# Optimization experiments

Measured on AMD Instinct MI355X. Metric: run time of the kernel, lower is better.

The kernel has to match this reference:

```python
import math
import jax, jax.numpy as jnp
from jax import lax

D_MODEL = 1024
BATCH = 8
SEQ = 2048
DEPTH = 4

GRID_W = 64
CTX_LEN = 256

CHUNK = 128
GM_WIDTH = D_MODEL
GM_GROUPS = 8
GM_GROUP_DIM = GM_WIDTH // GM_GROUPS
DA_HEADS = 8
DA_HEAD_DIM = 64
DA_V_DIM = 2 * DA_HEAD_DIM
DA_QK_WIDTH = DA_HEADS * 2 * DA_HEAD_DIM
DA_V_WIDTH = DA_HEADS * DA_V_DIM
ATTN_BLOCK = 128
ROPE_BASE = 10000.0
RW_HEAD = 64
RW_WIDTH = D_MODEL
RW_HEADS = RW_WIDTH // RW_HEAD
DECAY_LORA = 64
AAA_LORA = 64
GATE_LORA = 160
N_BRANCH = 3
D_FF = ((8 * D_MODEL + 3 * 256 - 1) // (3 * 256)) * 256

RMS_EPS = 1e-6
GN_EPS = 64e-5

GM_COLS = 2 * GM_WIDTH
DA_COLS = 2 * DA_QK_WIDTH + DA_V_WIDTH
RW_COLS = 3 * RW_WIDTH + 2 * DECAY_LORA + 2 * AAA_LORA + GATE_LORA
GATE_COLS = N_BRANCH * D_MODEL
P_TOTAL = GM_COLS + DA_COLS + RW_COLS + GATE_COLS
P_SPLITS = [GM_COLS, GM_COLS + DA_COLS, GM_COLS + DA_COLS + RW_COLS]
RW_SPLITS = [RW_WIDTH, 2 * RW_WIDTH, 3 * RW_WIDTH, 3 * RW_WIDTH + 2 * DECAY_LORA,
             3 * RW_WIDTH + 2 * DECAY_LORA + 2 * AAA_LORA]


def rms_norm(x, g):
    xf = x.astype(jnp.float32)
    y = xf * lax.rsqrt(jnp.mean(xf * xf, axis=-1, keepdims=True) + RMS_EPS)
    return (y * g.astype(jnp.float32)).astype(x.dtype)


def axial_rope_tables(n_rows):
    row = jnp.repeat(jnp.arange(n_rows), GRID_W).astype(jnp.float32)
    col = jnp.tile(jnp.arange(GRID_W), n_rows).astype(jnp.float32)
    axis_dim = DA_HEAD_DIM // 2
    inv_freq = ROPE_BASE ** (-jnp.arange(0, axis_dim, 2, dtype=jnp.float32) / axis_dim)
    ang = jnp.concatenate([row[:, None] * inv_freq, col[:, None] * inv_freq], axis=-1)
    ang = jnp.concatenate([ang, ang], axis=-1)
    return jnp.cos(ang), jnp.sin(ang)


def apply_rope(t, cos, sin):
    half = DA_HEAD_DIM // 2
    rot = jnp.concatenate([-t[..., half:], t[..., :half]], axis=-1)
    cs = cos[None, :, None, None, :]
    sn = sin[None, :, None, None, :]
    return (t * cs + rot * sn).astype(t.dtype)


def centred_shift(p):
    prev = jnp.pad(p[:, :-1], ((0, 0), (1, 0), (0, 0)))
    nxt = jnp.pad(p[:, 1:], ((0, 0), (0, 1), (0, 0)))
    return 0.5 * (prev + nxt)


def chunk_gmlp(p_gm, v_g, w_s, b_s):
    B, T, _ = p_gm.shape
    u = jax.nn.gelu(p_gm[..., :GM_WIDTH], approximate=False)
    v = rms_norm(jax.nn.gelu(p_gm[..., GM_WIDTH:], approximate=False), v_g)
    v = v.reshape(B, T // CHUNK, CHUNK, GM_GROUPS, GM_GROUP_DIM)
    f = jnp.einsum('gts,bnsgc->bntgc', w_s, v) + b_s.T[None, None, :, :, None]
    return u * f.reshape(B, T, GM_WIDTH)


def qk_heads(p, g):
    return rms_norm(p.reshape(p.shape[0], p.shape[1], DA_HEADS, 2, DA_HEAD_DIM), g)


def diff_attend(q, k, v, lam):
    s = jnp.einsum('bqhcd,bkhcd->bhcqk', q, k).astype(jnp.float32) * (DA_HEAD_DIM ** -0.5)
    p = jax.nn.softmax(s, axis=-1)
    pd = (p[:, :, 0] - lam * p[:, :, 1]).astype(v.dtype)
    return jnp.einsum('bhqk,bkhe->bqhe', pd, v)


def diff_out(o, subln_g, lam_init):
    o = rms_norm(o, subln_g) * (1.0 - lam_init)
    return o.reshape(o.shape[0], o.shape[1], DA_V_WIDTH)


def rwkv_prep(p_rw, lp):
    B, T, _ = p_rw.shape
    z = p_rw + lp['rw_mu'] * (centred_shift(p_rw) - p_rw)
    zr, zk, zv, zw, za, zg = jnp.split(z, RW_SPLITS, axis=-1)
    zw = zw.reshape(B, T, 2, DECAY_LORA)
    za = za.reshape(B, T, 2, AAA_LORA)
    w_log = -jax.nn.softplus(-(lp['rw_w0'] + jnp.einsum('btdr,drc->btdc', jnp.tanh(zw), lp['rw_w2']))) - 0.5
    decay = jnp.exp(-jnp.exp(w_log.astype(jnp.float32)))
    a = jax.nn.sigmoid((lp['rw_a0'] + jnp.einsum('btdr,drc->btdc', za, lp['rw_a2'])).astype(jnp.float32))
    kk = (zk * lp['rw_kk']).astype(jnp.float32).reshape(B, T, RW_HEADS, RW_HEAD)
    kk = kk / jnp.maximum(jnp.sqrt(jnp.sum(kk * kk, axis=-1, keepdims=True)), 1e-12)
    kd = zk.astype(jnp.float32)[:, :, None, :] * (1.0 + (a - 1.0) * lp['rw_ka'].astype(jnp.float32))
    heads = lambda t: t.reshape(t.shape[:-1] + (RW_HEADS, RW_HEAD))
    return dict(r=heads(zr.astype(jnp.float32)), v=heads(zv.astype(jnp.float32)), kk=kk,
                decay=heads(decay), kd=heads(kd), a=heads(a), zg=zg)


def rwkv_scan(w, k, v, a_vec, b_vec, r, state0, reverse, with_outputs):
    xs = (w, k, v, a_vec, b_vec) + ((r,) if with_outputs else ())
    xs = tuple(jnp.moveaxis(t, 1, 0) for t in xs)

    def step(S, inp):
        w_t, k_t, v_t, a_t, b_t = inp[:5]
        sa = jnp.einsum('bhij,bhj->bhi', S, a_t)
        S = S * w_t[:, :, None, :] + sa[..., None] * b_t[:, :, None, :] + v_t[..., None] * k_t[:, :, None, :]
        y = jnp.einsum('bhij,bhj->bhi', S, inp[5]) if with_outputs else None
        return S, y

    S, ys = lax.scan(step, state0, xs, reverse=reverse)
    return S, (jnp.moveaxis(ys, 0, 1) if with_outputs else None)


def rwkv_run(pr, states0, with_outputs):
    finals, ys = [], []
    for d in range(2):
        S, y = rwkv_scan(pr['decay'][:, :, d], pr['kd'][:, :, d], pr['v'], -pr['kk'],
                         pr['kk'] * pr['a'][:, :, d], pr['r'], states0[d], d == 1, with_outputs)
        finals.append(S)
        ys.append(y)
    return finals, (ys[0] + ys[1] if with_outputs else None)


def rwkv_out(pr, y, lp, dtype):
    B, T = y.shape[0], y.shape[1]
    mean = jnp.mean(y, axis=-1, keepdims=True)
    var = jnp.mean(jnp.square(y - mean), axis=-1, keepdims=True)
    yn = ((y - mean) * lax.rsqrt(var + GN_EPS)).reshape(B, T, RW_WIDTH) * lp['rw_ln_w'] + lp['rw_ln_b']
    kd_sum = pr['kd'][:, :, 0] + pr['kd'][:, :, 1]
    bonus = jnp.sum(pr['r'] * kd_sum * lp['rw_rk'].astype(jnp.float32), axis=-1, keepdims=True) * pr['v']
    g = jax.nn.sigmoid(pr['zg']) @ lp['rw_g2']
    return ((yn + bonus.reshape(B, T, RW_WIDTH)) * g).astype(dtype)


def merge_branches(a, b, c, gate_p, lp):
    gates = jax.nn.sigmoid(gate_p).reshape(gate_p.shape[0], gate_p.shape[1], N_BRANCH, D_MODEL)
    m = (gates[:, :, 0] * (a @ lp['w_br_a']) + gates[:, :, 1] * (b @ lp['w_br_b'])
         + gates[:, :, 2] * (c @ lp['w_br_c']))
    return m @ lp['w_o']


def token_mixers(h_lat, h_ctx, lp, cos, sin, lam_init, ctx_out):
    B, T, _ = h_lat.shape
    gm_l, da_l, rw_l, gt_l = jnp.split(h_lat @ lp['w_in'], P_SPLITS, axis=-1)
    gm_c, da_c, rw_c, gt_c = jnp.split(h_ctx @ lp['w_in'], P_SPLITS, axis=-1)

    a_l = chunk_gmlp(gm_l, lp['gm_v_g'], lp['gm_ws'], lp['gm_bs'])

    q_l = apply_rope(qk_heads(da_l[..., :DA_QK_WIDTH], lp['da_q_g']), cos, sin)
    k_l = apply_rope(qk_heads(da_l[..., DA_QK_WIDTH:2 * DA_QK_WIDTH], lp['da_k_g']), cos, sin)
    v_l = da_l[..., 2 * DA_QK_WIDTH:].reshape(B, T, DA_HEADS, DA_V_DIM)
    k_c = qk_heads(da_c[..., DA_QK_WIDTH:2 * DA_QK_WIDTH], lp['da_k_g'])
    v_c = da_c[..., 2 * DA_QK_WIDTH:].reshape(B, -1, DA_HEADS, DA_V_DIM)
    lq1, lk1, lq2, lk2 = lp['da_lambda'].astype(jnp.float32)
    lam = jnp.exp(jnp.sum(lq1 * lk1)) - jnp.exp(jnp.sum(lq2 * lk2)) + lam_init
    k_all = jnp.concatenate([k_l, k_c], axis=1)
    v_all = jnp.concatenate([v_l, v_c], axis=1)
    n_blk = T // ATTN_BLOCK
    qb = jnp.moveaxis(q_l.reshape(B, n_blk, ATTN_BLOCK, DA_HEADS, 2, DA_HEAD_DIM), 1, 0)
    ob = lax.map(lambda qi: diff_attend(qi, k_all, v_all, lam), qb)
    o_l = jnp.moveaxis(ob, 0, 1).reshape(B, T, DA_HEADS, DA_V_DIM)
    b_l = diff_out(o_l, lp['da_subln_g'], lam_init)

    pr_c = rwkv_prep(rw_c, lp)
    zero = jnp.zeros((B, RW_HEADS, RW_HEAD, RW_HEAD), jnp.float32)
    states_c, y_c = rwkv_run(pr_c, (zero, zero), ctx_out)
    pr_l = rwkv_prep(rw_l, lp)
    _, y_l = rwkv_run(pr_l, states_c, True)
    c_l = rwkv_out(pr_l, y_l, lp, h_lat.dtype)

    out_l = merge_branches(a_l, b_l, c_l, gt_l, lp)
    if not ctx_out:
        return out_l, None

    a_c = chunk_gmlp(gm_c, lp['gm_v_g'], lp['gm_ws'], lp['gm_bs'])
    q_c = qk_heads(da_c[..., :DA_QK_WIDTH], lp['da_q_g'])
    b_c = diff_out(diff_attend(q_c, k_c, v_c, lam), lp['da_subln_g'], lam_init)
    c_c = rwkv_out(pr_c, y_c, lp, h_ctx.dtype)
    out_c = merge_branches(a_c, b_c, c_c, gt_c, lp)
    return out_l, out_c


def swiglu(h, wi, wo):
    gt, up = jnp.split(h @ wi, 2, axis=-1)
    return (jax.nn.silu(gt) * up) @ wo


def setup_inputs(seed: int = 0) -> dict:
    key = jax.random.key(seed)
    ks = iter(jax.random.split(key, 40))
    nrm = lambda shape, scale: jax.random.normal(next(ks), shape, jnp.float32) * scale
    uni = lambda shape, lo, hi: jax.random.uniform(next(ks), shape, jnp.float32, lo, hi)
    L, D = DEPTH, D_MODEL
    return {
        'x': nrm((BATCH, SEQ, D), 1.0),
        'c': nrm((BATCH, D), 1.0),
        'ctx': nrm((BATCH, CTX_LEN, D), 1.0),
        'c_ctx': nrm((D,), 1.0),
        'ada_w': nrm((L, D, 6 * D), D ** -0.5),
        'ada_b': nrm((L, 6 * D), 0.02),
        'norm1_g': 1.0 + nrm((L, D), 0.02),
        'norm2_g': 1.0 + nrm((L, D), 0.02),
        'w_in': nrm((L, D, P_TOTAL), D ** -0.5),
        'gm_v_g': 1.0 + nrm((L, GM_WIDTH), 0.02),
        'gm_ws': nrm((L, GM_GROUPS, CHUNK, CHUNK), CHUNK ** -0.5),
        'gm_bs': 1.0 + nrm((L, GM_GROUPS, CHUNK), 0.02),
        'da_q_g': 1.0 + nrm((L, DA_HEAD_DIM), 0.02),
        'da_k_g': 1.0 + nrm((L, DA_HEAD_DIM), 0.02),
        'da_lambda': nrm((L, 4, DA_HEAD_DIM), 0.1),
        'da_subln_g': 1.0 + nrm((L, DA_V_DIM), 0.02),
        'rw_mu': uni((L, RW_COLS), 0.0, 1.0),
        'rw_w0': uni((L, 2, RW_WIDTH), -5.0, 1.0),
        'rw_w2': nrm((L, 2, DECAY_LORA, RW_WIDTH), 0.1),
        'rw_a0': nrm((L, 2, RW_WIDTH), 0.1),
        'rw_a2': nrm((L, 2, AAA_LORA, RW_WIDTH), 0.5 * AAA_LORA ** -0.5),
        'rw_g2': nrm((L, GATE_LORA, RW_WIDTH), GATE_LORA ** -0.5),
        'rw_kk': 0.85 + nrm((L, RW_WIDTH), 0.02),
# ... rest of the reference not shown
```

## Files before the change

kernel.hip:

```cpp
#include <hip/hip_runtime.h>
#include <hip/hip_cooperative_groups.h>
#include <cstdio>
#include <cstdint>
namespace cg = cooperative_groups;
namespace pg8 {
#define PG8_LAS __attribute__((address_space(3)))
typedef unsigned short bf16_t;
typedef short bf16x8 __attribute__((ext_vector_type(8)));
typedef float f32x4 __attribute__((ext_vector_type(4)));
typedef unsigned u32x4 __attribute__((ext_vector_type(4)));
constexpr int BM = 256, BK = 64, HALF = 128, HTB = HALF * BK * 2  , STAGE_BYTES = 8 * HTB, NXCD = 8, WGM = 8;

__host__ __device__ __forceinline__ int lds_byte(int r, int c) { const int st = (r >> 4) * 2 + (c >> 5), rr = r & 15, cc = c & 31, ob = rr * 64 + cc * 2; return st * 1024 + (ob ^ (((ob >> 9) & 1) << 5)); }
__host__ __device__ __forceinline__ void stage_rc(int b, int& R, int& C) { const int st = b / 1024, sb = b % 1024, swz = sb ^ (((sb >> 9) & 1) << 5); R = (st >> 1) * 16 + swz / 64; C = (st & 1) * 32 + (swz % 64) / 2; }
__host__ __device__ __forceinline__ int perm32(int rho) { const int n = rho >> 4, i = rho & 15; return 8 * (i >> 2) + 4 * n + (i & 3); }

struct Unit { int pm, pn; };
struct Gemm { const bf16_t* A; const bf16_t* Bt; int M, N, K; };

struct StaticOrder {
    int nM, nN, nwg, G, c;
    __host__ __device__ void init(int M, int N, int G_, int c_) { nM = M / BM; nN = N / BM; nwg = nM * nN; G = G_; c = c_; }
    __host__ __device__ bool next(int i, Unit& u) const {
        const long L = (long)i * G + c; if (L >= nwg) return false;
// ... 440 lines not shown
        {
            const bf16_t* GUr = GU; float uu0[16], uu1[16], bb[16];
#pragma unroll
            for (int reg = 0; reg < 16; ++reg) {
                const int t = tt * 32 + (reg & 3) + 8 * (reg >> 2) + 4 * h; const size_t i0 = (R0 + t) * 1024 + g * 128 + chh * 64 + r;
                bb[reg] = bsp[g * 128 + t]; uu0[reg] = bf2f(GUr[i0]); uu1[reg] = bf2f(GUr[i0 + 32]);
            }
            asm volatile("" ::: "memory");
#pragma unroll
            for (int reg = 0; reg < 16; ++reg) {
                const int t = tt * 32 + (reg & 3) + 8 * (reg >> 2) + 4 * h; const size_t i0 = (R0 + t) * 1024 + g * 128 + chh * 64 + r;
                GU[i0] = f2bf(uu0[reg] * (acc0[reg] + bb[reg])); GU[i0 + 32] = f2bf(uu1[reg] * (acc1[reg] + bb[reg]));
            }
        }
        __syncthreads();
    }
}
__device__ __forceinline__ void qk_rows(CArgs& a, int l, int gw, int ngw, int lane) {
    bf16_t* Q = (bf16_t*)(a.ws + WS_Q); bf16_t* K = (bf16_t*)(a.ws + WS_K);
    const float* RC = (const float*)(a.ws + WS_ROPE); const float* RS = RC + 2048 * 32;
    const int part = lane & 3;
    float gq[16], gk[16];
    load16f(a.in[12] + l * 64 + 16 * part, gq); load16f(a.in[13] + l * 64 + 16 * part, gk);
    for (int row = gw; row < M; row += ngw) {
        float xq[16], xk[16], cs[16], sn[16];
        unpack16(Q + (size_t)row * 1024 + 16 * lane, xq); unpack16(K + (size_t)row * 1024 + 16 * lane, xk);
        const bool lat = row < ML;
        if (lat) { const int t = row & 2047; load16f(RC + t * 32 + 16 * (part & 1), cs); load16f(RS + t * 32 + 16 * (part & 1), sn); }
        float sq = 0.f, sk = 0.f;
#pragma unroll
        for (int j = 0; j < 16; ++j) { sq += xq[j] * xq[j]; sk += xk[j] * xk[j]; }
        const float rq = rsqrtf(quad_sum(sq) * (1.f / 64.f) + 1e-6f), rk = rsqrtf(quad_sum(sk) * (1.f / 64.f) + 1e-6f);
#pragma unroll
        for (int j = 0; j < 16; ++j) { xq[j] = xq[j] * rq * gq[j]; xk[j] = xk[j] * rk * gk[j]; }
        if (lat) {
            const float sgn = part < 2 ? -1.f : 1.f;
#pragma unroll
            for (int j = 0; j < 16; ++j) {
                const float pq = quad_xor2(xq[j]), pk = quad_xor2(xk[j]);
                xq[j] = xq[j] * cs[j] + sgn * pq * sn[j]; xk[j] = xk[j] * cs[j] + sgn * pk * sn[j];
            }
        }
#pragma unroll
        for (int j = 0; j < 16; ++j) xq[j] *= QSCALE;
        pack16(Q + (size_t)row * 1024 + 16 * lane, xq); pack16(K + (size_t)row * 1024 + 16 * lane, xk);
    }
}
__device__ __forceinline__ void lora_in_rows(CArgs& a, int l, int gw, int ngw, int lane) {
    const bf16_t* RW = (const bf16_t*)(a.ws + WS_RW); bf16_t* LW = (bf16_t*)(a.ws + WS_LIW); bf16_t* LA = (bf16_t*)(a.ws + WS_LIA); bf16_t* LG = (bf16_t*)(a.ws + WS_LIG);
    const float* mu = a.in[16] + l * 3488 + 3072;
    f32x4 m0 = {0.f, 0.f, 0.f, 0.f}, m1 = m0;
    if (lane < 52) { m0 = *(const f32x4*)(mu + 8 * lane); m1 = *(const f32x4*)(mu + 8 * lane + 4); }
    for (int row = gw; row < M; row += ngw) {
        int t, Tn; if (row < ML) { t = row & 2047; Tn = 2048; } else { t = (row - ML) & 255; Tn = 256; }
        const bool hp = t > 0, hn = t < Tn - 1;
        if (lane < 52) {
            const bf16_t* p = RW + (size_t)row * RWP + 3072 + 8 * lane;
            f32x4 x0, x1, p0 = {0.f, 0.f, 0.f, 0.f}, p1 = p0, n0 = p0, n1 = p0;
            unpack8(*(const u32x4*)p, x0, x1);
            if (hp) unpack8(*(const u32x4*)(p - RWP), p0, p1);
            if (hn) unpack8(*(const u32x4*)(p + RWP), n0, n1);
            f32x4 z0 = x0 + m0 * (0.5f * (p0 + n0) - x0), z1 = x1 + m1 * (0.5f * (p1 + n1) - x1);
            const int j = 8 * lane;
            if (j < 128) { z0 = (f32x4){tanhf(z0.x), tanhf(z0.y), tanhf(z0.z), tanhf(z0.w)}; z1 = (f32x4){tanhf(z1.x), tanhf(z1.y), tanhf(z1.z), tanhf(z1.w)}; *(u32x4*)(LW + (size_t)row * 128 + j) = pack8(z0, z1); }
            else if (j < 256) { *(u32x4*)(LA + (size_t)row * 128 + j - 128) = pack8(z0, z1); }
            else { *(u32x4*)(LG + (size_t)row * 256 + j - 256) = pack8(sig4(z0), sig4(z1)); }
        } else {
            unsigned z_ = 0u; asm volatile("" : "+v"(z_)); *(u32x4*)(LG + (size_t)row * 256 + 160 + (lane - 52) * 8) = (u32x4){z_, z_, z_, z_};
        }
    }
}

__device__ __forceinline__ void scan_unit(const TI ti, CArgs& a, int l, int u, bool ctx_out, unsigned char* ldsg) {
    const int tid = ti.tid, lane = tid & 63, w = tid >> 6;
    const int b = u >> 5, hh = (u >> 1) & 15, d = u & 1;
    const int si = tid >> 3, jq = tid & 7;
    LAS float* L = (LAS float*)ldsg;
    const bf16_t* RW = (const bf16_t*)(a.ws + WS_RW);
    const bf16_t* DEC = (const bf16_t*)(a.ws + (d ? WS_DEC1 : WS_GV));
    const bf16_t* AA = (const bf16_t*)(a.ws + (d ? WS_AA1 : WS_AA0));
    bf16_t* Y = (bf16_t*)(a.ws + (d ? WS_Y1 : WS_H));
    const int ch = hh * 64 + lane;
    const float* mu = a.in[16] + l * 3488;
    const float mur = mu[ch], muk = mu[1024 + ch], muv = mu[2048 + ch], kkg = a.in[22][l * 1024 + ch], kag = a.in[23][l * 1024 + ch];
    f32x4 S0 = {0.f, 0.f, 0.f, 0.f}, S1 = {0.f, 0.f, 0.f, 0.f};
    unsigned raw[4][9]; unsigned dcr[4], aar[4];
    constexpr int NC = 72;
#define SCAN_CHUNK(n, base, Tn, t0, wy) int base, Tn, t0; bool wy; { int ci; if ((n) < 8) { base = ML + b * 256; Tn = 256; ci = d ? 7 - (n) : (n); wy = ctx_out; } else { base = b * 2048; Tn = 2048; ci = d ? 71 - (n) : (n) - 8; wy = true; } t0 = ci * 32; }
#define SCAN_LOAD(n) do { SCAN_CHUNK(n, base_, Tn_, t0_, wy_); (void)wy_; _Pragma("unroll") for (int i4 = 0; i4 < 4; ++i4) { const int t = t0_ + w + 8 * i4; const size_t row = (size_t)(base_ + t); \
        const bf16_t* p = RW + row * RWP + ch; const bool hp = t > 0, hn = t < Tn_ - 1; \
        const int op_ = hp ? -RWP : 0, on_ = hn ? RWP : 0;     \
        _Pragma("unroll") for (int X = 0; X < 3; ++X) { raw[i4][3 * X + 0] = (unsigned)p[X * 1024 + op_]; raw[i4][3 * X + 1] = (unsigned)p[X * 1024]; raw[i4][3 * X + 2] = (unsigned)p[X * 1024 + on_]; } \
        dcr[i4] = (unsigned)DEC[row * 1024 + ch]; aar[i4] = (unsigned)AA[row * 1024 + ch]; } } while (0)
#define SCAN_STORE(n) do { LAS float* Bf = L + ((n) & 1) * 12288; SCAN_CHUNK(n, base_, Tn_, t0_, wy_); (void)wy_; (void)base_; _Pragma("unroll") for (int i4 = 0; i4 < 4; ++i4) { const int tk = w + 8 * i4; \
        const float mp_ = (t0_ + tk > 0) ? 0.5f : 0.f, mn_ = (t0_ + tk < Tn_ - 1) ? 0.5f : 0.f; \
        const float xr = bf2f(raw[i4][1]), xk = bf2f(raw[i4][4]), xv = bf2f(raw[i4][7]); \
        const float zr = xr + mur * ((mp_ * bf2f(raw[i4][0]) + mn_ * bf2f(raw[i4][2])) - xr); \
        const float zk = xk + muk * ((mp_ * bf2f(raw[i4][3]) + mn_ * bf2f(raw[i4][5])) - xk); \
        const float zv = xv + muv * ((mp_ * bf2f(raw[i4][6]) + mn_ * bf2f(raw[i4][8])) - xv); \
        const float kkv = zk * kkg; const float ssq = wave_sum(kkv * kkv); const float kkn = kkv / fmaxf(sqrtf(ssq), 1e-12f); \
        const float ad = bf2f(aar[i4]); const float wv_ = __expf(bf2f(dcr[i4])); const float kd = zk * (1.f + (ad - 1.f) * kag); \
        Bf[0 * 2048 + tk * 64 + lane] = wv_; Bf[1 * 2048 + tk * 64 + lane] = kd; Bf[2 * 2048 + tk * 64 + lane] = -kkn; \
        Bf[3 * 2048 + tk * 64 + lane] = kkn * ad; Bf[4 * 2048 + tk * 64 + lane] = zr; Bf[5 * 2048 + tk * 64 + lane] = zv; } } while (0)
    SCAN_LOAD(0); SCAN_STORE(0);
    __syncthreads();
    for (int n = 0; n < NC; ++n) {
        if (n + 1 < NC) SCAN_LOAD(n + 1);
        LAS const float* Bf = L + (n & 1) * 12288; LAS float* Yb = L + 24576 + (n & 1) * 2048;
#define STEP_LOAD(P, sidx) LAS const float* q##P = Bf + (sidx) * 64 + 8 * jq + hoff; \
            const f32x4 w0##P = *(LAS const f32x4*)(q##P), w1##P = *(LAS const f32x4*)(q##P + hdq), k0##P = *(LAS const f32x4*)(q##P + 2048), k1##P = *(LAS const f32x4*)(q##P + 2048 + hdq), \
                        a0##P = *(LAS const f32x4*)(q##P + 4096), a1##P = *(LAS const f32x4*)(q##P + 4096 + hdq), b0##P = *(LAS const f32x4*)(q##P + 6144), b1##P = *(LAS const f32x4*)(q##P + 6144 + hdq), \
                        r0##P = *(LAS const f32x4*)(q##P + 8192), r1##P = *(LAS const f32x4*)(q##P + 8192 + hdq); const float vi##P = Bf[5 * 2048 + (sidx) * 64 + si];
#define STEP_MATH(P, sidx) { const f32x4 ta = S0 * a0##P + S1 * a1##P; const float sa = dpp_sum8((ta.x + ta.y) + (ta.z + ta.w)); \
            S0 = S0 * w0##P + (sa * b0##P + vi##P * k0##P); S1 = S1 * w1##P + (sa * b1##P + vi##P * k1##P); \
            const f32x4 ty = S0 * r0##P + S1 * r1##P; const float y = dpp_sum8((ty.x + ty.y) + (ty.z + ty.w)); if (jq == 0) Yb[(sidx) * 64 + si] = y; }
        const int hoff = (si & 1) * 4, hdq = 4 - 2 * hoff;
        const int sdir = d ? -1 : 1; int sc = d ? 31 : 0;
        f32x4 cw0, cw1, ck0, ck1, ca0, ca1, cb0, cb1, cr0, cr1; float cvi;
        { STEP_LOAD(X, sc); cw0 = w0X; cw1 = w1X; ck0 = k0X; ck1 = k1X; ca0 = a0X; ca1 = a1X; cb0 = b0X; cb1 = b1X; cr0 = r0X; cr1 = r1X; cvi = viX; }
        for (int ss = 0; ss < 32; ss += 2) {
            const int s0i = sc, s1i = sc + sdir; int s2i = sc + 2 * sdir; s2i = (ss + 2 < 32) ? s2i : s1i;
            STEP_LOAD(B, s1i);
            { const f32x4 w0A = cw0, w1A = cw1, k0A = ck0, k1A = ck1, a0A = ca0, a1A = ca1, b0A = cb0, b1A = cb1, r0A = cr0, r1A = cr1; const float viA = cvi; STEP_MATH(A, s0i); }
            STEP_LOAD(C, s2i);
            STEP_MATH(B, s1i);
            cw0 = w0C; cw1 = w1C; ck0 = k0C; ck1 = k1C; ca0 = a0C; ca1 = a1C; cb0 = b0C; cb1 = b1C; cr0 = r0C; cr1 = r1C; cvi = viC;
            sc += 2 * sdir;
        }
#undef STEP_LOAD
#undef STEP_MATH
        if (n + 1 < NC) SCAN_STORE(n + 1);
        __syncthreads();
        {
            SCAN_CHUNK(n, base_, Tn_, t0_, wy_); (void)Tn_;
            if (wy_) {
#pragma unroll
                for (int i4 = 0; i4 < 4; ++i4) { const int tk = w + 8 * i4; Y[(size_t)(base_ + t0_ + tk) * 1024 + ch] = f2bf(Yb[tk * 64 + lane]); }
            }
        }
    }
    __syncthreads();
#undef SCAN_CHUNK
#undef SCAN_LOAD
#undef SCAN_STORE
}

__device__ __forceinline__ bf16x8 pk8f(float f0, float f1, float f2, float f3, float f4, float f5, float f6, float f7) {
    u32x4 p; p.x = pkbf(f0, f1); p.y = pkbf(f2, f3); p.z = pkbf(f4, f5); p.w = pkbf(f6, f7); return __builtin_bit_cast(bf16x8, p);
}
__device__ __forceinline__ void scan_unit_mfma(const TI ti, CArgs& a, int l, int u, bool ctx_out, unsigned char* ldsg) {
    const int tid = ti.tid, lane = tid & 63, w = __builtin_amdgcn_readfirstlane(tid >> 6);
    const int b = u >> 5, hh = (u >> 1) & 15, d = u & 1;
    LAS unsigned char* L = (LAS unsigned char*)ldsg;
    constexpr int NCH = 144, RING = 6, BUFB = 17664, O_AR = 0, O_BK = 4608, O_BKT = 9216, O_VTT = 14336, O_PC = 17408, O_NT = RING * BUFB;
#define SC2_CHUNK(C, base, Tn, cc, wy) int base, Tn, cc; bool wy; if ((C) < 16) { base = ML + b * 256; Tn = 256; cc = (C); wy = ctx_out; } else { base = b * 2048; Tn = 2048; cc = (C) - 16; wy = true; }
#define SC2_TOK(Tn, cc, t) (d ? (Tn) - 1 - (16 * (cc) + (t)) : 16 * (cc) + (t))
    if (w < 2) {
        const int it = w, r = lane & 31, h = lane >> 5;
        bf16_t* Y = (bf16_t*)(a.ws + (d ? WS_Y1 : WS_H));
        f32x16 ST0, ST1;
#pragma unroll
        for (int i = 0; i < 16; ++i) { ST0[i] = 0.f; ST1[i] = 0.f; }
        LAS float* NT = (LAS float*)(L + O_NT + it * 1024);
        const int thr = (r & 15) + (r >> 4);
        for (int n = 0; n < NCH + RING; ++n) {
            if (n >= RING) {
                const int C = n - RING;
                LAS const unsigned char* buf = L + (C % RING) * BUFB;
                f32x16 X;
#pragma unroll
                for (int i = 0; i < 16; ++i) X[i] = 0.f;
#pragma unroll
                for (int ks = 0; ks < 4; ++ks) {
                    const bf16x8 af = *(LAS const bf16x8*)(buf + O_BK + r * 144 + (16 * ks + 8 * h) * 2);
                    const bf16x8 bfr = *(LAS const bf16x8*)(buf + O_AR + r * 144 + (16 * ks + 8 * h) * 2);
                    X = MFMA32(af, bfr, X);
                }
#pragma unroll
                for (int rg = 0; rg < 16; ++rg) { const int s = (rg & 3) + 8 * ((rg >> 2) & 1) + 4 * h; X[rg] = (s < thr) ? X[rg] : 0.f; }
                if (r < 16) {
                    *(LAS f32x4*)(NT + r * 16 + 4 * h) = (f32x4){X[0], X[1], X[2], X[3]};
                    *(LAS f32x4*)(NT + r * 16 + 8 + 4 * h) = (f32x4){X[4], X[5], X[6], X[7]};
                }
                const bf16x8 xb0 = pk8f(X[0], X[1], X[2], X[3], X[4], X[5], X[6], X[7]);
                const bf16x8 xb1 = pk8f(X[8], X[9], X[10], X[11], X[12], X[13], X[14], X[15]);
                f32x16 Z;
#pragma unroll
                for (int i = 0; i < 16; ++i) Z[i] = 0.f;
#pragma unroll
                for (int jt = 0; jt < 2; ++jt) {
#pragma unroll
                    for (int s = 0; s < 2; ++s) {
                        LAS const unsigned char* ap = buf + O_AR + r * 144 + (32 * jt + 16 * s + 4 * h) * 2;
                        const s16x4 lo = *(LAS const s16x4*)ap, hi = *(LAS const s16x4*)(ap + 16);
                        const bf16x8 a2 = __builtin_shufflevector(lo, hi, 0, 1, 2, 3, 4, 5, 6, 7);
                        const bf16x8 stp = jt == 0 ? pk8f(ST0[8 * s], ST0[8 * s + 1], ST0[8 * s + 2], ST0[8 * s + 3], ST0[8 * s + 4], ST0[8 * s + 5], ST0[8 * s + 6], ST0[8 * s + 7])
                                                   : pk8f(ST1[8 * s], ST1[8 * s + 1], ST1[8 * s + 2], ST1[8 * s + 3], ST1[8 * s + 4], ST1[8 * s + 5], ST1[8 * s + 6], ST1[8 * s + 7]);
                        Z = MFMA32(a2, stp, Z);
                    }
                }
                LAS const unsigned char* vp = buf + O_VTT + (32 * it + r) * 48;
                {
                    const s16x4 lo = *(LAS const s16x4*)(vp + 8 * h), hi = *(LAS const s16x4*)(vp + 16 + 8 * h);
                    const bf16x8 vf = __builtin_shufflevector(lo, hi, 0, 1, 2, 3, 4, 5, 6, 7);
                    Z = MFMA32(xb1, vf, Z);
                }
                float o[8], g[16], uu[16];
#pragma unroll
                for (int q = 0; q < 8; ++q) o[q] = __shfl_xor(Z[q], 32);
#pragma unroll
                for (int e = 0; e < 4; ++e) {
                    g[e] = h ? o[e] : Z[e]; g[4 + e] = h ? Z[e] : o[e];
                    g[8 + e] = h ? o[4 + e] : Z[4 + e]; g[12 + e] = h ? Z[4 + e] : o[4 + e];
                }
                uu[0] = g[0];
#pragma unroll
                for (int t = 1; t < 16; ++t) {
                    float acc = g[t];
#pragma unroll
                    for (int s4 = 0; s4 < (t + 3) / 4; ++s4) {
                        const f32x4 nv = *(LAS const f32x4*)(NT + t * 16 + 4 * s4);
                        if (4 * s4 + 0 < t) acc = __builtin_fmaf(nv.x, uu[4 * s4 + 0], acc);
                        if (4 * s4 + 1 < t) acc = __builtin_fmaf(nv.y, uu[4 * s4 + 1], acc);
                        if (4 * s4 + 2 < t) acc = __builtin_fmaf(nv.z, uu[4 * s4 + 2], acc);
                        if (4 * s4 + 3 < t) acc = __builtin_fmaf(nv.w, uu[4 * s4 + 3], acc);
                    }
                    uu[t] = acc;
                }
                {
                    const bf16x8 uf = pk8f(h ? uu[4] : uu[0], h ? uu[5] : uu[1], h ? uu[6] : uu[2], h ? uu[7] : uu[3],
                                           h ? uu[12] : uu[8], h ? uu[13] : uu[9], h ? uu[14] : uu[10], h ? uu[15] : uu[11]);
                    Z = MFMA32(xb0, uf, Z);
                }
                {
                    SC2_CHUNK(C, base_, Tn_, cc_, wy_);
                    if (wy_) {
#pragma unroll
                        for (int q = 8; q < 16; ++q) {
                            const int t = (q & 3) + 8 * ((q >> 2) - 2) + 4 * h; const int tok = SC2_TOK(Tn_, cc_, t);
                            Y[(size_t)(base_ + tok) * 1024 + hh * 64 + 32 * it + r] = f2bf(Z[q]);
                        }
                    }
                }
                {
                    const bf16x8 un = pk8f(h ? uu[8] : uu[0], h ? uu[9] : uu[1], h ? uu[10] : uu[2], h ? uu[11] : uu[3],
                                           h ? uu[12] : uu[4], h ? uu[13] : uu[5], h ? uu[14] : uu[6], h ? uu[15] : uu[7]);
                    const bf16x8 vn = *(LAS const bf16x8*)(vp + 16 * h);
                    const bf16x8 a00 = *(LAS const bf16x8*)(buf + O_BKT + r * 80 + (8 * h) * 2), a01 = *(LAS const bf16x8*)(buf + O_BKT + r * 80 + (16 + 8 * h) * 2);
                    const bf16x8 a10 = *(LAS const bf16x8*)(buf + O_BKT + (32 + r) * 80 + (8 * h) * 2), a11 = *(LAS const bf16x8*)(buf + O_BKT + (32 + r) * 80 + (16 + 8 * h) * 2);
                    ST0 = MFMA32(a00, un, ST0); ST0 = MFMA32(a01, vn, ST0);
                    ST1 = MFMA32(a10, un, ST1); ST1 = MFMA32(a11, vn, ST1);
                    LAS const float* pc = (LAS const float*)(buf + O_PC);
#pragma unroll
                    for (int g4 = 0; g4 < 4; ++g4) {
                        const f32x4 p0 = *(LAS const f32x4*)(pc + 8 * g4 + 4 * h), p1 = *(LAS const f32x4*)(pc + 32 + 8 * g4 + 4 * h);
                        ST0[4 * g4] *= p0.x; ST0[4 * g4 + 1] *= p0.y; ST0[4 * g4 + 2] *= p0.z; ST0[4 * g4 + 3] *= p0.w;
                        ST1[4 * g4] *= p1.x; ST1[4 * g4 + 1] *= p1.y; ST1[4 * g4 + 2] *= p1.z; ST1[4 * g4 + 3] *= p1.w;
                    }
                }
            }
            __syncthreads();
        }
    } else {
        const int p = w - 2, ch = hh * 64 + lane;
        const bf16_t* RW = (const bf16_t*)(a.ws + WS_RW);
        const bf16_t* DEC = (const bf16_t*)(a.ws + (d ? WS_DEC1 : WS_GV));
        const bf16_t* AA = (const bf16_t*)(a.ws + (d ? WS_AA1 : WS_AA0));
        const float* mu = a.in[16] + l * 3488;
        const float mur = mu[ch], muk = mu[1024 + ch], muv = mu[2048 + ch], kkg = a.in[22][l * 1024 + ch], kag = a.in[23][l * 1024 + ch];
        LAS unsigned char* buf = L + p * BUFB;
        LAS bf16_t* AR = (LAS bf16_t*)(buf + O_AR); LAS bf16_t* BK = (LAS bf16_t*)(buf + O_BK); LAS bf16_t* BKT = (LAS bf16_t*)(buf + O_BKT); LAS bf16_t* VTT = (LAS bf16_t*)(buf + O_VTT);
        LAS float* PC = (LAS float*)(buf + O_PC);
        constexpr int NSTEP = (NCH / RING) * 4;
        unsigned nxt[4][11], cur[4][11];
#define SC2_LOAD(k) do { const int C_ = p + RING * ((k) >> 2); SC2_CHUNK(C_, base_, Tn_, cc_, wy_); (void)wy_; _Pragma("unroll") for (int i4 = 0; i4 < 4; ++i4) { \
            const int tok = SC2_TOK(Tn_, cc_, 4 * ((k) & 3) + i4); const size_t row = (size_t)(base_ + tok); const bf16_t* q_ = RW + row * RWP + ch; \
            const int op_ = tok > 0 ? -RWP : 0, on_ = tok < Tn_ - 1 ? RWP : 0; \
            _Pragma("unroll") for (int X = 0; X < 3; ++X) { nxt[i4][3 * X] = (unsigned)q_[X * 1024 + op_]; nxt[i4][3 * X + 1] = (unsigned)q_[X * 1024]; nxt[i4][3 * X + 2] = (unsigned)q_[X * 1024 + on_]; } \
            nxt[i4][9] = (unsigned)DEC[row * 1024 + ch]; nxt[i4][10] = (unsigned)AA[row * 1024 + ch]; } } while (0)
        SC2_LOAD(0);
        float Lsum = 0.f, ePprev = 1.f;
        for (int n = 0; n < NCH + RING; ++n) {
            const int e = n - p - 1;
            if (e >= 0 && (e % RING) < 4 && e / RING < NCH / RING) {
                const int k = 4 * (e / RING) + (e % RING);
#pragma unroll
                for (int i4 = 0; i4 < 4; ++i4)
#pragma unroll
                    for (int x = 0; x < 11; ++x) cur[i4][x] = nxt[i4][x];
                if (k + 1 < NSTEP) SC2_LOAD(k + 1);
                const int C_ = p + RING * (k >> 2); SC2_CHUNK(C_, base_, Tn_, cc_, wy_); (void)wy_; (void)base_;
#pragma unroll
                for (int i4 = 0; i4 < 4; ++i4) {
                    const int t = 4 * (k & 3) + i4; const int tok = SC2_TOK(Tn_, cc_, t);
                    if (t == 0) { Lsum = 0.f; ePprev = 1.f; }
                    const float mp_ = tok > 0 ? 0.5f : 0.f, mn_ = tok < Tn_ - 1 ? 0.5f : 0.f;
                    const float xr = bf2f(cur[i4][1]), xk = bf2f(cur[i4][4]), xv = bf2f(cur[i4][7]);
                    const float zr = xr + mur * ((mp_ * bf2f(cur[i4][0]) + mn_ * bf2f(cur[i4][2])) - xr);
                    const float zk = xk + muk * ((mp_ * bf2f(cur[i4][3]) + mn_ * bf2f(cur[i4][5])) - xk);
                    const float zv = xv + muv * ((mp_ * bf2f(cur[i4][6]) + mn_ * bf2f(cur[i4][8])) - xv);
                    const float kkv = zk * kkg; const float ssq = wave_sum(kkv * kkv); const float kkn = kkv / fmaxf(sqrtf(ssq), 1e-12f);
                    const float ad = bf2f(cur[i4][10]); const float kd = zk * (1.f + (ad - 1.f) * kag);
                    Lsum += bf2f(cur[i4][9]);
                    const float eP = __expf(Lsum), eI = __expf(-Lsum);
                    AR[t * 72 + lane] = f2bf(-kkn * ePprev); AR[(16 + t) * 72 + lane] = f2bf(zr * eP);
                    const bf16_t bt = f2bf(kkn * ad * eI), kt = f2bf(kd * eI);
                    BK[t * 72 + lane] = bt; BK[(16 + t) * 72 + lane] = kt;
                    BKT[lane * 40 + t] = bt; BKT[lane * 40 + 16 + t] = kt;
                    VTT[lane * 24 + t] = f2bf(zv);
                    if (t == 15) PC[lane] = eP;
                    ePprev = eP;
                }
            }
            __syncthreads();
        }
#undef SC2_LOAD
    }
    __syncthreads();
#undef SC2_CHUNK
#undef SC2_TOK
}

__device__ __forceinline__ void attn_unit(const TI ti, CArgs& a, int b, int hd, int qrow0, int st_lo, int st_hi, float mfix, float lam, float lam_init, const float* subg, unsigned char* ldsg) {
    const int tid = ti.tid, lane = tid & 63, w = tid >> 6, r = lane & 31, h = lane >> 5, qt = w >> 1, c = w & 1;
    bf16_t* Qb = (bf16_t*)(a.ws + WS_Q); const bf16_t* Kb = (const bf16_t*)(a.ws + WS_K); const bf16_t* Vb = (const bf16_t*)(a.ws + WS_V);
    LAS unsigned char* L = (LAS unsigned char*)ldsg;
    constexpr int KOFF = 0, VOFF = 17408, BUFB = 35840;
    bf16x8 qf[4];
    { const bf16_t* qp = Qb + (size_t)(qrow0 + qt * 32 + r) * 1024 + hd * 128 + c * 64 + 8 * h;
#pragma unroll
      for (int ks = 0; ks < 4; ++ks) qf[ks] = *(const bf16x8*)(qp + 16 * ks); }
    f32x16 O[4];
#pragma unroll
    for (int e = 0; e < 4; ++e)
#pragma unroll
        for (int i = 0; i < 16; ++i) O[e][i] = 0.f;
    float lsum = 0.f;
    u32x4 kreg[2], vreg[2];
#define ATT_KROW(kk) ((kk) < 2048 ? (size_t)(b * 2048 + (kk)) : (size_t)(ML + b * 256 + (kk) - 2048))
#define ATT_LOAD(st) do { _Pragma("unroll") for (int i = 0; i < 2; ++i) { const int p = tid + 512 * i, key = p >> 4, dc = p & 15; kreg[i] = *(const u32x4*)(Kb + ATT_KROW((st) * 64 + key) * 1024 + hd * 128 + dc * 8); } \
        const bf16_t* vp = Vb + ATT_KROW((st) * 64 + lane) * 1024 + hd * 128 + w * 16; vreg[0] = *(const u32x4*)vp; vreg[1] = *(const u32x4*)(vp + 8); } while (0)
#define ATT_STORE(bufi) do { LAS unsigned char* Bb = L + (bufi) * BUFB; _Pragma("unroll") for (int i = 0; i < 2; ++i) { const int p = tid + 512 * i, key = p >> 4, dc = p & 15; *(LAS u32x4*)(Bb + KOFF + key * 272 + dc * 16) = kreg[i]; } \
        LAS bf16_t* vt = (LAS bf16_t*)(Bb + VOFF) + (w * 16) * 72 + lane; \
        _Pragma("unroll") for (int e = 0; e < 4; ++e) { vt[(2 * e) * 72] = (bf16_t)(vreg[0][e] & 0xffffu); vt[(2 * e + 1) * 72] = (bf16_t)(vreg[0][e] >> 16); \
            vt[(8 + 2 * e) * 72] = (bf16_t)(vreg[1][e] & 0xffffu); vt[(8 + 2 * e + 1) * 72] = (bf16_t)(vreg[1][e] >> 16); } } while (0)
    ATT_LOAD(st_lo); ATT_STORE(0);
    __syncthreads();
    for (int st = st_lo; st < st_hi; ++st) {
        const int bi = (st - st_lo) & 1;
        if (st + 1 < st_hi) ATT_LOAD(st + 1);
        LAS const unsigned char* Bb = L + bi * BUFB;
#pragma unroll
        for (int sub = 0; sub < 2; ++sub) {
            f32x16 Sx;
#pragma unroll
            for (int i = 0; i < 16; ++i) Sx[i] = 0.f;
#pragma unroll
            for (int ks = 0; ks < 4; ++ks) {
                const bf16x8 kf = *(LAS const bf16x8*)(Bb + KOFF + (sub * 32 + r) * 272 + (c * 64 + 16 * ks + 8 * h) * 2);
                Sx = MFMA32(kf, qf[ks], Sx);
            }
            float p[16];
#pragma unroll
            for (int i = 0; i < 16; ++i) { p[i] = __builtin_amdgcn_exp2f(Sx[i] - mfix); lsum += p[i]; }
            u32x4 pw0, pw1;
            pw0.x = pkbf(p[0], p[1]); pw0.y = pkbf(p[2], p[3]); pw0.z = pkbf(p[4], p[5]); pw0.w = pkbf(p[6], p[7]);
            pw1.x = pkbf(p[8], p[9]); pw1.y = pkbf(p[10], p[11]); pw1.z = pkbf(p[12], p[13]); pw1.w = pkbf(p[14], p[15]);
            const bf16x8 pb0 = __builtin_bit_cast(bf16x8, pw0), pb1 = __builtin_bit_cast(bf16x8, pw1);
#pragma unroll
            for (int et = 0; et < 4; ++et) {
#pragma unroll
                for (int s = 0; s < 2; ++s) {
                    LAS const unsigned char* va = Bb + VOFF + (et * 32 + r) * 144 + (sub * 32 + 16 * s + 4 * h) * 2;
                    const s16x4 lo = *(LAS const s16x4*)va, hi = *(LAS const s16x4*)(va + 16);
                    const bf16x8 vf = __builtin_shufflevector(lo, hi, 0, 1, 2, 3, 4, 5, 6, 7);
                    O[et] = MFMA32(vf, s ? pb1 : pb0, O[et]);
                }
            }
        }
        if (st + 1 < st_hi) ATT_STORE(bi ^ 1);
        __syncthreads();
    }
#undef ATT_KROW
#undef ATT_LOAD
#undef ATT_STORE
    const float ltot = lsum + __shfl_xor(lsum, 32);
    const float linv = 1.f / ltot;
    LAS float* X = (LAS float*)L + qt * 4096;
    if (c == 1) {
#pragma unroll
        for (int e = 0; e < 4; ++e)
#pragma unroll
            for (int i = 0; i < 16; ++i) X[(e * 16 + i) * 64 + lane] = O[e][i] * linv;
    }
    __syncthreads();
    if (c == 0) {
        float ssq = 0.f;
#pragma unroll
        for (int e = 0; e < 4; ++e)
#pragma unroll
            for (int i = 0; i < 16; ++i) { const float o = O[e][i] * linv - lam * X[(e * 16 + i) * 64 + lane]; O[e][i] = o; ssq += o * o; }
        ssq += __shfl_xor(ssq, 32);
        const float sc = rsqrtf(ssq * (1.f / 128.f) + 1e-6f) * (1.f - lam_init);
        bf16_t* op = Qb + (size_t)(qrow0 + qt * 32 + r) * 1024 + hd * 128;
#pragma unroll
        for (int e = 0; e < 4; ++e)
#pragma unroll
            for (int g4 = 0; g4 < 4; ++g4) {
                const int e0 = e * 32 + 8 * g4 + 4 * h; const f32x4 sg = *(const f32x4*)(subg + e0);
                u32x2 o; o.x = pkbf(O[e][4 * g4 + 0] * sc * sg.x, O[e][4 * g4 + 1] * sc * sg.y); o.y = pkbf(O[e][4 * g4 + 2] * sc * sg.z, O[e][4 * g4 + 3] * sc * sg.w);
                *(u32x2*)(op + e0) = o;
            }
    }
    __syncthreads();
}
__device__ __forceinline__ void ph_attn(const TI ti, CArgs& a, int l, bool ctx_out, unsigned char* ldsg) {
    const int lane = ti.tid & 63;
    const float gqm = fabsf(a.in[12][l * 64 + lane]), gkm = fabsf(a.in[13][l * 64 + lane]);
    float mq = gqm, mk = gkm;
#pragma unroll
    for (int o = 1; o < 64; o <<= 1) { mq = fmaxf(mq, __shfl_xor(mq, o)); mk = fmaxf(mk, __shfl_xor(mk, o)); }
    const float mfix = 8.f * mq * mk * 1.4426950408889634f * 1.03f;
    const float* lp = a.in[14] + l * 256;
    const float s1 = wave_sum(lp[lane] * lp[64 + lane]), s2 = wave_sum(lp[128 + lane] * lp[192 + lane]);
    const float lam_init = 0.8f - 0.6f * expf(-0.3f * (float)l);
    const float lam = expf(s1) - expf(s2) + lam_init;
    const float* subg = a.in[15] + l * 128;
    const int nun = 1024 + (ctx_out ? 128 : 0);
    for (int u = ti.bid; u < nun; u += ti.nblk) {
        if (u < 1024) { const int bh = u >> 4, qb = u & 15; attn_unit(ti, a, bh >> 3, bh & 7, (bh >> 3) * 2048 + qb * 128, 0, 36, mfix, lam, lam_init, subg, ldsg); }
        else { const int v = u - 1024, bh = v >> 1, qb = v & 1; attn_unit(ti, a, bh >> 3, bh & 7, ML + (bh >> 3) * 256 + qb * 128, 32, 36, mfix, lam, lam_init, subg, ldsg); }
    }
}

__device__ __forceinline__ void up8(const bf16_t* p, float (&x)[8]) { const u32x4 v = *(const u32x4*)p;
#pragma unroll
    for (int i = 0; i < 4; ++i) { x[2 * i] = bf2f(v[i] & 0xffffu); x[2 * i + 1] = bf2f(v[i] >> 16); } }
__device__ __forceinline__ void ld8f(const float* p, float (&x)[8]) { const f32x4 u = *(const f32x4*)p, v = *(const f32x4*)(p + 4); x[0] = u.x; x[1] = u.y; x[2] = u.z; x[3] = u.w; x[4] = v.x; x[5] = v.y; x[6] = v.z; x[7] = v.w; }
__device__ __forceinline__ void shift8(const bf16_t* p, const float* mu, bool hp, bool hn, float (&z)[8]) {
    float x[8], xp[8], xn[8], m[8];
#pragma unroll
    for (int j = 0; j < 8; ++j) { xp[j] = 0.f; xn[j] = 0.f; }
    up8(p, x); if (hp) up8(p - RWP, xp); if (hn) up8(p + RWP, xn); ld8f(mu, m);
#pragma unroll
    for (int j = 0; j < 8; ++j) z[j] = x[j] + m[j] * (0.5f * (xp[j] + xn[j]) - x[j]);
}
__device__ __forceinline__ void rwkv_out_rows(CArgs& a, int l, int nrows, int gw, int ngw, int lane) {
    const bf16_t* RW = (const bf16_t*)(a.ws + WS_RW); const bf16_t* Y0 = (const bf16_t*)(a.ws + WS_H); bf16_t* Y1 = (bf16_t*)(a.ws + WS_Y1);
    const bf16_t* A0 = (const bf16_t*)(a.ws + WS_AA0); const bf16_t* A1 = (const bf16_t*)(a.ws + WS_AA1); const bf16_t* G = (const bf16_t*)(a.ws + WS_G);
    const float* mu = a.in[16] + l * 3488;
    for (int it = gw; it < 2 * nrows; it += ngw) {
        const int row = it >> 1, c0 = (it & 1) * 512 + 8 * lane;
        int t, Tn; if (row < ML) { t = row & 2047; Tn = 2048; } else { t = (row - ML) & 255; Tn = 256; }
        const bool hp = t > 0, hn = t < Tn - 1;
        const size_t idx = (size_t)row * 1024 + c0;
        float y[8], y1[8], g[8], a0[8], a1[8], zr[8], zk[8], zv[8], lnw[8], lnb[8], ka[8], rk[8];
        up8(Y0 + idx, y); up8(Y1 + idx, y1); up8(G + idx, g); up8(A0 + idx, a0); up8(A1 + idx, a1);
        const bf16_t* p = RW + (size_t)row * RWP + c0;
        shift8(p, mu + c0, hp, hn, zr); shift8(p + 1024, mu + 1024 + c0, hp, hn, zk); shift8(p + 2048, mu + 2048 + c0, hp, hn, zv);
        ld8f(a.in[25] + l * 1024 + c0, lnw); ld8f(a.in[26] + l * 1024 + c0, lnb); ld8f(a.in[23] + l * 1024 + c0, ka); ld8f(a.in[24] + l * 1024 + c0, rk);
        float sm = 0.f;
#pragma unroll
        for (int j = 0; j < 8; ++j) { y[j] += y1[j]; sm += y[j]; }
        const float mean = dpp_sum8(sm) * (1.f / 64.f);
        float sv = 0.f, sb = 0.f;
#pragma unroll
        for (int j = 0; j < 8; ++j) { y[j] -= mean; sv += y[j] * y[j]; const float kds = zk[j] * ((1.f + (a0[j] - 1.f) * ka[j]) + (1.f + (a1[j] - 1.f) * ka[j])); sb += zr[j] * kds * rk[j]; }
        const float rstd = rsqrtf(dpp_sum8(sv) * (1.f / 64.f) + 64e-5f), bsum = dpp_sum8(sb);
        u32x4 o;
#pragma unroll
        for (int j = 0; j < 4; ++j) o[j] = pkbf(((y[2 * j] * rstd * lnw[2 * j] + lnb[2 * j]) + bsum * zv[2 * j]) * g[2 * j], ((y[2 * j + 1] * rstd * lnw[2 * j + 1] + lnb[2 * j + 1]) + bsum * zv[2 * j + 1]) * g[2 * j + 1]);
        *(u32x4*)(Y1 + idx) = o;
    }
}

#define XB_TMO      128
#define XB_XCNT(j)  (256  + 64 * (j))
#define XB_XSUB(j)  (1280 + 64 * (j))
#define XB_XGEN(j)  (2304 + 64 * (j))
#define XB_TOP      3328
#define XB_TOPGEN   3392
#define XCD_BAR_WORDS 3456
#define XB_SPIN_CAP (1u << 20)

__device__ __forceinline__ unsigned xb_ld(unsigned* p)              { return __hip_atomic_load(p, __ATOMIC_RELAXED, __HIP_MEMORY_SCOPE_AGENT); }
__device__ __forceinline__ unsigned xb_add(unsigned* p, unsigned v) { return __hip_atomic_fetch_add(p, v, __ATOMIC_RELAXED, __HIP_MEMORY_SCOPE_AGENT); }
__device__ __forceinline__ unsigned xb_xcc_id() { return (unsigned)__builtin_amdgcn_s_getreg((3 << 11) | 20) & 0xFu; }
#define XB_SPIN(cond, bar) do { unsigned _sp = 0; while (cond) { __builtin_amdgcn_s_sleep(1); \
    if ((++_sp & 255u) == 0u) { if (xb_ld(&(bar)[XB_TMO])) break; if (_sp > XB_SPIN_CAP) { atomicAdd(&(bar)[XB_TMO], 1u); break; } } } } while (0)

struct XcdBarrier {
    unsigned* bar; unsigned x;
    volatile LAS unsigned* st;
};

__device__ __forceinline__ XcdBarrier xcd_barrier_post(unsigned* bar, volatile LAS unsigned* st) {
    XcdBarrier b; b.bar = bar; b.x = xb_xcc_id(); b.st = st;
    if (threadIdx.x == 0) (void)xb_add(&bar[XB_XCNT(b.x)], 1u);
    return b;
}
__device__ __forceinline__ void xcd_barrier_complete(unsigned* bar, unsigned x, unsigned& nloc, unsigned& nx) {
    const unsigned G = gridDim.x * gridDim.y * gridDim.z;
    unsigned sum, cnt, mine, sp = 0u;
    for (;;) {
        sum = 0u; cnt = 0u; mine = 0u;
#pragma unroll
        for (unsigned j = 0; j < 16; ++j) { const unsigned c = xb_ld(&bar[XB_XCNT(j)]); sum += c; cnt += (c > 0u) ? 1u : 0u; mine = (j == x) ? c : mine; }
        if (sum == G) break;
        __builtin_amdgcn_s_sleep(1);
        if ((++sp & 255u) == 0u) { if (xb_ld(&bar[XB_TMO])) break; if (sp > XB_SPIN_CAP) { atomicAdd(&bar[XB_TMO], 1u); break; } }
    }
    nloc = mine > 0u ? mine : 1u; nx = cnt > 0u ? cnt : 1u;
}

__device__ __forceinline__ void xcd_barrier(const XcdBarrier& b) {
    asm volatile("s_waitcnt vmcnt(0)" ::: "memory");
    __syncthreads();
    if (threadIdx.x == 0) {
        unsigned* bar = b.bar;
        __builtin_amdgcn_s_waitcnt(0);
        unsigned nloc = b.st[0], nx = b.st[1];
        if (nloc == 0u) { xcd_barrier_complete(bar, b.x, nloc, nx); b.st[0] = nloc; b.st[1] = nx; }
        const unsigned old = xb_add(&bar[XB_XSUB(b.x)], 1u);
        const unsigned gen = old / nloc;
        if (old + 1u == (gen + 1u) * nloc) {
            __builtin_amdgcn_fence(__ATOMIC_RELEASE, "agent");
            asm volatile("s_waitcnt vmcnt(0)" ::: "memory");
            const unsigned og = xb_add(&bar[XB_TOP], 1u);
// ... 127 lines not shown
```

Baseline: 9.190 ms.

## Offload intra-chunk scan matrix to producer waves and streamline attention V loads

The per-chunk intra-chunk interaction matrix X (MFMA plus causal mask) moves off the serial scan waves and onto producer waves. They write it into the ring buffer as bf16 fragments plus a transposed f32 copy, so the consumer only loads it. The consumer's triangular solve becomes a forward-substitution form that reads the new layout. Attention V is stored in a permuted order so each fragment is one 16-byte LDS load, and the softmax offset is folded into the accumulator init. Smaller tweaks: rsqrt normalisation and branchless prefix resets. LDS per ring slot grows, and the new producer branch condition is intricate.

```diff
diff --git a/kernel.hip b/kernel.hip
--- a/kernel.hip
+++ b/kernel.hip
@@ -616,7 +616,7 @@
     const int tid = ti.tid, lane = tid & 63, w = __builtin_amdgcn_readfirstlane(tid >> 6);
     const int b = u >> 5, hh = (u >> 1) & 15, d = u & 1;
     LAS unsigned char* L = (LAS unsigned char*)ldsg;
-    constexpr int NCH = 144, RING = 6, BUFB = 17664, O_AR = 0, O_BK = 4608, O_BKT = 9216, O_VTT = 14336, O_PC = 17408, O_NT = RING * BUFB;
+    constexpr int NCH = 144, RING = 6, BUFB = 20736, O_AR = 0, O_BK = 4608, O_BKT = 9216, O_VTT = 14336, O_PC = 17408, O_NS = 17664, O_XF = 18688;
 #define SC2_CHUNK(C, base, Tn, cc, wy) int base, Tn, cc; bool wy; if ((C) < 16) { base = ML + b * 256; Tn = 256; cc = (C); wy = ctx_out; } else { base = b * 2048; Tn = 2048; cc = (C) - 16; wy = true; }
 #define SC2_TOK(Tn, cc, t) (d ? (Tn) - 1 - (16 * (cc) + (t)) : 16 * (cc) + (t))
     if (w < 2) {
@@ -625,29 +625,11 @@
         f32x16 ST0, ST1;
 #pragma unroll
         for (int i = 0; i < 16; ++i) { ST0[i] = 0.f; ST1[i] = 0.f; }
-        LAS float* NT = (LAS float*)(L + O_NT + it * 1024);
-        const int thr = (r & 15) + (r >> 4);
         for (int n = 0; n < NCH + RING; ++n) {
             if (n >= RING) {
                 const int C = n - RING;
                 LAS const unsigned char* buf = L + (C % RING) * BUFB;
-                f32x16 X;
-#pragma unroll
-                for (int i = 0; i < 16; ++i) X[i] = 0.f;
-#pragma unroll
-                for (int ks = 0; ks < 4; ++ks) {
-                    const bf16x8 af = *(LAS const bf16x8*)(buf + O_BK + r * 144 + (16 * ks + 8 * h) * 2);
-                    const bf16x8 bfr = *(LAS const bf16x8*)(buf + O_AR + r * 144 + (16 * ks + 8 * h) * 2);
-                    X = MFMA32(af, bfr, X);
-                }
-#pragma unroll
-                for (int rg = 0; rg < 16; ++rg) { const int s = (rg & 3) + 8 * ((rg >> 2) & 1) + 4 * h; X[rg] = (s < thr) ? X[rg] : 0.f; }
-                if (r < 16) {
-                    *(LAS f32x4*)(NT + r * 16 + 4 * h) = (f32x4){X[0], X[1], X[2], X[3]};
-                    *(LAS f32x4*)(NT + r * 16 + 8 + 4 * h) = (f32x4){X[4], X[5], X[6], X[7]};
-                }
-                const bf16x8 xb0 = pk8f(X[0], X[1], X[2], X[3], X[4], X[5], X[6], X[7]);
-                const bf16x8 xb1 = pk8f(X[8], X[9], X[10], X[11], X[12], X[13], X[14], X[15]);
+                const bf16x8 xb0 = *(LAS const bf16x8*)(buf + O_XF + lane * 16), xb1 = *(LAS const bf16x8*)(buf + O_XF + 1024 + lane * 16);
                 f32x16 Z;
 #pragma unroll
                 for (int i = 0; i < 16; ++i) Z[i] = 0.f;
@@ -677,19 +659,21 @@
                     g[e] = h ? o[e] : Z[e]; g[4 + e] = h ? Z[e] : o[e];
                     g[8 + e] = h ? o[4 + e] : Z[4 + e]; g[12 + e] = h ? Z[4 + e] : o[4 + e];
                 }
-                uu[0] = g[0];
-#pragma unroll
-                for (int t = 1; t < 16; ++t) {
-                    float acc = g[t];
-#pragma unroll
-                    for (int s4 = 0; s4 < (t + 3) / 4; ++s4) {
-                        const f32x4 nv = *(LAS const f32x4*)(NT + t * 16 + 4 * s4);
-                        if (4 * s4 + 0 < t) acc = __builtin_fmaf(nv.x, uu[4 * s4 + 0], acc);
-                        if (4 * s4 + 1 < t) acc = __builtin_fmaf(nv.y, uu[4 * s4 + 1], acc);
-                        if (4 * s4 + 2 < t) acc = __builtin_fmaf(nv.z, uu[4 * s4 + 2], acc);
-                        if (4 * s4 + 3 < t) acc = __builtin_fmaf(nv.w, uu[4 * s4 + 3], acc);
+                {
+                    LAS const float* NS = (LAS const float*)(buf + O_NS);
+#pragma unroll
+                    for (int t = 0; t < 16; ++t) uu[t] = g[t];
+#pragma unroll
+                    for (int s = 0; s < 15; ++s) {
+#pragma unroll
+                        for (int t4 = (s + 1) / 4; t4 < 4; ++t4) {
+                            const f32x4 nv = *(LAS const f32x4*)(NS + s * 16 + 4 * t4);
+                            if (4 * t4 + 0 > s) uu[4 * t4 + 0] = __builtin_fmaf(nv.x, uu[s], uu[4 * t4 + 0]);
+                            if (4 * t4 + 1 > s) uu[4 * t4 + 1] = __builtin_fmaf(nv.y, uu[s], uu[4 * t4 + 1]);
+                            if (4 * t4 + 2 > s) uu[4 * t4 + 2] = __builtin_fmaf(nv.z, uu[s], uu[4 * t4 + 2]);
+                            if (4 * t4 + 3 > s) uu[4 * t4 + 3] = __builtin_fmaf(nv.w, uu[s], uu[4 * t4 + 3]);
+                        }
                     }
-                    uu[t] = acc;
                 }
                 {
                     const bf16x8 uf = pk8f(h ? uu[4] : uu[0], h ? uu[5] : uu[1], h ? uu[6] : uu[2], h ? uu[7] : uu[3],
@@ -757,13 +741,13 @@
 #pragma unroll
                 for (int i4 = 0; i4 < 4; ++i4) {
                     const int t = 4 * (k & 3) + i4; const int tok = SC2_TOK(Tn_, cc_, t);
-                    if (t == 0) { Lsum = 0.f; ePprev = 1.f; }
+                    Lsum = (t == 0) ? 0.f : Lsum; ePprev = (t == 0) ? 1.f : ePprev;
                     const float mp_ = tok > 0 ? 0.5f : 0.f, mn_ = tok < Tn_ - 1 ? 0.5f : 0.f;
                     const float xr = bf2f(cur[i4][1]), xk = bf2f(cur[i4][4]), xv = bf2f(cur[i4][7]);
                     const float zr = xr + mur * ((mp_ * bf2f(cur[i4][0]) + mn_ * bf2f(cur[i4][2])) - xr);
                     const float zk = xk + muk * ((mp_ * bf2f(cur[i4][3]) + mn_ * bf2f(cur[i4][5])) - xk);
                     const float zv = xv + muv * ((mp_ * bf2f(cur[i4][6]) + mn_ * bf2f(cur[i4][8])) - xv);
-                    const float kkv = zk * kkg; const float ssq = wave_sum(kkv * kkv); const float kkn = kkv / fmaxf(sqrtf(ssq), 1e-12f);
+                    const float kkv = zk * kkg; const float ssq = wave_sum(kkv * kkv); const float kkn = kkv * rsqrtf(fmaxf(ssq, 1e-24f));
                     const float ad = bf2f(cur[i4][10]); const float kd = zk * (1.f + (ad - 1.f) * kag);
                     Lsum += bf2f(cur[i4][9]);
                     const float eP = __expf(Lsum), eI = __expf(-Lsum);
@@ -772,9 +756,29 @@
                     BK[t * 72 + lane] = bt; BK[(16 + t) * 72 + lane] = kt;
                     BKT[lane * 40 + t] = bt; BKT[lane * 40 + 16 + t] = kt;
                     VTT[lane * 24 + t] = f2bf(zv);
-                    if (t == 15) PC[lane] = eP;
+                    PC[lane] = eP;
                     ePprev = eP;
                 }
+            } else if (e >= 0 && (e % RING) == 4 && e / RING < NCH / RING) {
+                const int r = lane & 31, h = lane >> 5, thr = (r & 15) + (r >> 4);
+                f32x16 X;
+#pragma unroll
+                for (int i = 0; i < 16; ++i) X[i] = 0.f;
+#pragma unroll
+                for (int ks = 0; ks < 4; ++ks) {
+                    const bf16x8 af = *(LAS const bf16x8*)(buf + O_BK + r * 144 + (16 * ks + 8 * h) * 2);
+                    const bf16x8 bfr = *(LAS const bf16x8*)(buf + O_AR + r * 144 + (16 * ks + 8 * h) * 2);
+                    X = MFMA32(af, bfr, X);
+                }
+#pragma unroll
+                for (int rg = 0; rg < 16; ++rg) { const int s = (rg & 3) + 8 * ((rg >> 2) & 1) + 4 * h; X[rg] = (s < thr) ? X[rg] : 0.f; }
+                if (r < 16) {
+                    LAS float* NS = (LAS float*)(buf + O_NS);
+#pragma unroll
+                    for (int rg = 0; rg < 8; ++rg) NS[((rg & 3) + 8 * (rg >> 2) + 4 * h) * 16 + r] = X[rg];
+                }
+                *(LAS bf16x8*)(buf + O_XF + lane * 16) = pk8f(X[0], X[1], X[2], X[3], X[4], X[5], X[6], X[7]);
+                *(LAS bf16x8*)(buf + O_XF + 1024 + lane * 16) = pk8f(X[8], X[9], X[10], X[11], X[12], X[13], X[14], X[15]);
             }
             __syncthreads();
         }
@@ -805,7 +809,7 @@
 #define ATT_LOAD(st) do { _Pragma("unroll") for (int i = 0; i < 2; ++i) { const int p = tid + 512 * i, key = p >> 4, dc = p & 15; kreg[i] = *(const u32x4*)(Kb + ATT_KROW((st) * 64 + key) * 1024 + hd * 128 + dc * 8); } \
         const bf16_t* vp = Vb + ATT_KROW((st) * 64 + lane) * 1024 + hd * 128 + w * 16; vreg[0] = *(const u32x4*)vp; vreg[1] = *(const u32x4*)(vp + 8); } while (0)
 #define ATT_STORE(bufi) do { LAS unsigned char* Bb = L + (bufi) * BUFB; _Pragma("unroll") for (int i = 0; i < 2; ++i) { const int p = tid + 512 * i, key = p >> 4, dc = p & 15; *(LAS u32x4*)(Bb + KOFF + key * 272 + dc * 16) = kreg[i]; } \
-        LAS bf16_t* vt = (LAS bf16_t*)(Bb + VOFF) + (w * 16) * 72 + lane; \
+        LAS bf16_t* vt = (LAS bf16_t*)(Bb + VOFF) + (w * 16) * 72 + ((lane & 48) + 8 * ((lane >> 2) & 1) + 4 * ((lane >> 3) & 1) + (lane & 3));   \
         _Pragma("unroll") for (int e = 0; e < 4; ++e) { vt[(2 * e) * 72] = (bf16_t)(vreg[0][e] & 0xffffu); vt[(2 * e + 1) * 72] = (bf16_t)(vreg[0][e] >> 16); \
             vt[(8 + 2 * e) * 72] = (bf16_t)(vreg[1][e] & 0xffffu); vt[(8 + 2 * e + 1) * 72] = (bf16_t)(vreg[1][e] >> 16); } } while (0)
     ATT_LOAD(st_lo); ATT_STORE(0);
@@ -818,7 +822,7 @@
         for (int sub = 0; sub < 2; ++sub) {
             f32x16 Sx;
 #pragma unroll
-            for (int i = 0; i < 16; ++i) Sx[i] = 0.f;
+            for (int i = 0; i < 16; ++i) Sx[i] = -mfix;
 #pragma unroll
             for (int ks = 0; ks < 4; ++ks) {
                 const bf16x8 kf = *(LAS const bf16x8*)(Bb + KOFF + (sub * 32 + r) * 272 + (c * 64 + 16 * ks + 8 * h) * 2);
@@ -826,7 +830,7 @@
             }
             float p[16];
 #pragma unroll
-            for (int i = 0; i < 16; ++i) { p[i] = __builtin_amdgcn_exp2f(Sx[i] - mfix); lsum += p[i]; }
+            for (int i = 0; i < 16; ++i) { p[i] = __builtin_amdgcn_exp2f(Sx[i]); lsum += p[i]; }
             u32x4 pw0, pw1;
             pw0.x = pkbf(p[0], p[1]); pw0.y = pkbf(p[2], p[3]); pw0.z = pkbf(p[4], p[5]); pw0.w = pkbf(p[6], p[7]);
             pw1.x = pkbf(p[8], p[9]); pw1.y = pkbf(p[10], p[11]); pw1.z = pkbf(p[12], p[13]); pw1.w = pkbf(p[14], p[15]);
@@ -835,9 +839,7 @@
             for (int et = 0; et < 4; ++et) {
 #pragma unroll
                 for (int s = 0; s < 2; ++s) {
-                    LAS const unsigned char* va = Bb + VOFF + (et * 32 + r) * 144 + (sub * 32 + 16 * s + 4 * h) * 2;
-                    const s16x4 lo = *(LAS const s16x4*)va, hi = *(LAS const s16x4*)(va + 16);
-                    const bf16x8 vf = __builtin_shufflevector(lo, hi, 0, 1, 2, 3, 4, 5, 6, 7);
+                    const bf16x8 vf = *(LAS const bf16x8*)(Bb + VOFF + (et * 32 + r) * 144 + (sub * 32 + 16 * s + 8 * h) * 2);
                     O[et] = MFMA32(vf, s ? pb1 : pb0, O[et]);
                 }
             }
```

New measurement: 8.821 ms. -4.0%, faster.
